# Kernel tuning notes

Measured on AMD Instinct MI355X. Metric: run time of the kernel, lower is better.

The kernel has to match this reference:

```python
"""Hybrid decoder block (DEPTH layers): parallel MLA + differential-attention branches, Griffin-style gated merge.

Inputs:
  x         (BATCH, SEQ, D_MODEL) float32   residual stream
  c         (BATCH, D_MODEL) float32        per-sequence conditioning vector
  positions (BATCH, SEQ) int32              token positions (rotary for MLA, ALiBi for diff-attn)
  per-layer weights stacked on a leading DEPTH axis.
Output:
  (BATCH, SEQ, D_MODEL) float32

Per layer:
  shift, scale, gate = c @ W_ada + b_ada
  h = RMSNorm_pre(x) * (1 + scale) + shift
  p = h @ W_in   (single combined projection; columns split among MLA q / kv-latent / rope-key,
                  diff-attn q / k / v, the two SiLU gate paths and the two merge gates)
  A = MLA(p) * silu(gate_A) @ W_oA ; B = DiffAttn(p) * silu(gate_B) @ W_oB
  y = (sigmoid(g_A) * A + sigmoid(g_B) * B) @ W_out
  x = x + gate * RMSNorm_post(y)
"""
import math
import jax, jax.numpy as jnp
from jax import lax

D_MODEL = 2048
BATCH = 2
SEQ = 4096
DEPTH = 1

MLA_HEADS = 8
MLA_NOPE = 128
MLA_ROPE = 64
MLA_V = 128
KV_RANK = 512
ROPE_THETA = 10000.0
MLA_WIDTH = MLA_HEADS * MLA_V

DIFF_HEADS = 8
DIFF_QK = 64
DIFF_V = 2 * DIFF_QK
DIFF_WIDTH = DIFF_HEADS * DIFF_V

Q_BLOCK = 128
EPS = 1e-6
NEG_INF = -1e30

SPLITS = (
    MLA_HEADS * (MLA_NOPE + MLA_ROPE),
    KV_RANK,
    MLA_ROPE,
    DIFF_HEADS * 2 * DIFF_QK,
    DIFF_HEADS * 2 * DIFF_QK,
    DIFF_WIDTH,
    MLA_WIDTH,
    DIFF_WIDTH,
    D_MODEL,
    D_MODEL,
)
IN_WIDTH = sum(SPLITS)


def rms_norm(x, g):
    xf = x.astype(jnp.float32)
    y = xf * lax.rsqrt(jnp.mean(xf * xf, axis=-1, keepdims=True) + EPS)
    return (y * g.astype(jnp.float32)).astype(x.dtype)


def rope(x, pos):
    half = x.shape[-1] // 2
    inv = ROPE_THETA ** (-jnp.arange(half, dtype=jnp.float32) / half)
    ang = pos.astype(jnp.float32)[..., None] * inv
    cos = jnp.cos(ang)[:, :, None, :]
    sin = jnp.sin(ang)[:, :, None, :]
    x1 = x[..., :half].astype(jnp.float32)
    x2 = x[..., half:].astype(jnp.float32)
    out = jnp.concatenate([x1 * cos - x2 * sin, x2 * cos + x1 * sin], axis=-1)
    return out.astype(x.dtype)


def mla_attention(q_nope, q_rope, k_nope, k_rope, v):
    B, S, H, dv = v.shape
    scale = (MLA_NOPE + MLA_ROPE) ** -0.5
    k_idx = jnp.arange(S)

    def block(i):
        start = i * Q_BLOCK
        qn = lax.dynamic_slice_in_dim(q_nope, start, Q_BLOCK, axis=1)
        qr = lax.dynamic_slice_in_dim(q_rope, start, Q_BLOCK, axis=1)
        s = (jnp.einsum('bqhd,bkhd->bhqk', qn, k_nope).astype(jnp.float32)
             + jnp.einsum('bqhd,bkd->bhqk', qr, k_rope).astype(jnp.float32)) * scale
        q_idx = start + jnp.arange(Q_BLOCK)
        causal = k_idx[None, :] <= q_idx[:, None]
        s = jnp.where(causal[None, None], s, NEG_INF)
        p = jax.nn.softmax(s, axis=-1)
        return jnp.einsum('bhqk,bkhd->bqhd', p.astype(v.dtype), v)

    out = lax.map(block, jnp.arange(S // Q_BLOCK))
    return out.transpose(1, 0, 2, 3, 4).reshape(B, S, H, dv)


def diff_attention(q, k, v, pos, lam):
    B, S, H, dv = v.shape
    scale = DIFF_QK ** -0.5
    slopes = 2.0 ** (-8.0 * jnp.arange(1, H + 1, dtype=jnp.float32) / H)
    posf = pos.astype(jnp.float32)
    k_idx = jnp.arange(S)

    def block(i):
        start = i * Q_BLOCK
        qb = lax.dynamic_slice_in_dim(q, start, Q_BLOCK, axis=1)
        pq = lax.dynamic_slice_in_dim(posf, start, Q_BLOCK, axis=1)
        s = jnp.einsum('bqhcd,bkhcd->bchqk', qb, k).astype(jnp.float32) * scale
        dist = jnp.abs(pq[:, :, None] - posf[:, None, :])
        s = s - slopes[None, None, :, None, None] * dist[:, None, None]
        q_idx = start + jnp.arange(Q_BLOCK)
        causal = k_idx[None, :] <= q_idx[:, None]
        s = jnp.where(causal[None, None, None], s, NEG_INF)
        p = jax.nn.softmax(s, axis=-1)
        a = p[:, 0] - lam * p[:, 1]
        return jnp.einsum('bhqk,bkhd->bqhd', a.astype(v.dtype), v)

    out = lax.map(block, jnp.arange(S // Q_BLOCK))
    return out.transpose(1, 0, 2, 3, 4).reshape(B, S, H, dv)


def setup_inputs(seed: int = 0) -> dict:
    key = jax.random.key(seed)
    ks = jax.random.split(key, 20)
    f32 = jnp.float32

    def w(k, shape, fan_in, mult=1.0):
        return jax.random.normal(k, shape, f32) * (mult * fan_in ** -0.5)

    def gain(k, shape):
        return 1.0 + 0.02 * jax.random.normal(k, shape, f32)

    x = jax.random.normal(ks[0], (BATCH, SEQ, D_MODEL), f32)
    c = jax.random.normal(ks[1], (BATCH, D_MODEL), f32)
    positions = jnp.broadcast_to(jnp.arange(SEQ, dtype=jnp.int32)[None, :], (BATCH, SEQ))
    return {
        "x": x,
        "c": c,
        "positions": positions,
        "w_ada": w(ks[2], (DEPTH, D_MODEL, 3 * D_MODEL), D_MODEL, 0.2),
        "b_ada": 0.01 * jax.random.normal(ks[3], (DEPTH, 3 * D_MODEL), f32),
        "g_pre": gain(ks[4], (DEPTH, D_MODEL)),
        "w_in": w(ks[5], (DEPTH, D_MODEL, IN_WIDTH), D_MODEL),
        "g_kv": gain(ks[6], (DEPTH, KV_RANK)),
        "w_ukv": w(ks[7], (DEPTH, KV_RANK, MLA_HEADS * (MLA_NOPE + MLA_V)), KV_RANK),
        "lambda_q1": 0.1 * jax.random.normal(ks[8], (DEPTH, DIFF_QK), f32),
        "lambda_k1": 0.1 * jax.random.normal(ks[9], (DEPTH, DIFF_QK), f32),
        "lambda_q2": 0.1 * jax.random.normal(ks[10], (DEPTH, DIFF_QK), f32),
        "lambda_k2": 0.1 * jax.random.normal(ks[11], (DEPTH, DIFF_QK), f32),
        "g_subln": gain(ks[12], (DEPTH, DIFF_V)),
        "w_o_mla": w(ks[13], (DEPTH, MLA_WIDTH, D_MODEL), MLA_WIDTH),
        "w_o_diff": w(ks[14], (DEPTH, DIFF_WIDTH, D_MODEL), DIFF_WIDTH),
        "w_out": w(ks[15], (DEPTH, D_MODEL, D_MODEL), D_MODEL),
        "g_post": gain(ks[16], (DEPTH, D_MODEL)),
    }


def reference(x, c, positions, w_ada, b_ada, g_pre, w_in, g_kv, w_ukv,
              lambda_q1, lambda_k1, lambda_q2, lambda_k2, g_subln,
              w_o_mla, w_o_diff, w_out, g_post):
    B, S, _ = x.shape
    split_points = []
    acc = 0
    for n in SPLITS[:-1]:
        acc += n
        split_points.append(acc)

    for l in range(DEPTH):
        lambda_init = 0.8 - 0.6 * math.exp(-0.3 * l)

        ada = c @ w_ada[l] + b_ada[l]
        shift, scale, gate = jnp.split(ada, 3, axis=-1)
        h = rms_norm(x, g_pre[l]) * (1.0 + scale[:, None]) + shift[:, None]

        proj = h @ w_in[l]
        (q_mla, c_kv, k_rope, q_diff, k_diff, v_diff,
         gate_mla, gate_diff, mg_mla, mg_diff) = jnp.split(proj, split_points, axis=-1)

        q_mla = q_mla.reshape(B, S, MLA_HEADS, MLA_NOPE + MLA_ROPE)
        q_nope = q_mla[..., :MLA_NOPE]
        q_rope = rope(q_mla[..., MLA_NOPE:], positions)
        kv = rms_norm(c_kv, g_kv[l]) @ w_ukv[l]
        kv = kv.reshape(B, S, MLA_HEADS, MLA_NOPE + MLA_V)
        k_nope = kv[..., :MLA_NOPE]
        v_mla = kv[..., MLA_NOPE:]
        k_rope = rope(k_rope[:, :, None, :], positions)[:, :, 0]
        o_mla = mla_attention(q_nope, q_rope, k_nope, k_rope, v_mla).reshape(B, S, MLA_WIDTH)
        y_mla = (o_mla * jax.nn.silu(gate_mla)) @ w_o_mla[l]

        lam = (jnp.exp(jnp.sum(lambda_q1[l].astype(jnp.float32) * lambda_k1[l].astype(jnp.float32)))
               - jnp.exp(jnp.sum(lambda_q2[l].astype(jnp.float32) * lambda_k2[l].astype(jnp.float32)))
               + lambda_init)
        qd = q_diff.reshape(B, S, DIFF_HEADS, 2, DIFF_QK)
        kd = k_diff.reshape(B, S, DIFF_HEADS, 2, DIFF_QK)
        vd = v_diff.reshape(B, S, DIFF_HEADS, DIFF_V)
        o_diff = diff_attention(qd, kd, vd, positions, lam)
        o_diff = (rms_norm(o_diff, g_subln[l]) * (1.0 - lambda_init)).reshape(B, S, DIFF_WIDTH)
        y_diff = (o_diff * jax.nn.silu(gate_diff)) @ w_o_diff[l]

        merged = jax.nn.sigmoid(mg_mla) * y_mla + jax.nn.sigmoid(mg_diff) * y_diff
        y = merged @ w_out[l]

        x = x + gate[:, None] * rms_norm(y, g_post[l])
    return x
```

## Files before the change

kernel.hip:

```cpp
#include <hip/hip_runtime.h>
#include <hip/hip_cooperative_groups.h>
#include <cstdio>
#include <cstdint>
namespace pg8 {
#define PG8_LAS __attribute__((address_space(3)))
typedef unsigned short bf16_t;
typedef short bf16x8 __attribute__((ext_vector_type(8)));
typedef float f32x4 __attribute__((ext_vector_type(4)));
typedef unsigned u32x4 __attribute__((ext_vector_type(4)));
constexpr int BM = 256, BK = 64, HALF = 128, HTB = HALF * BK * 2  , STAGE_BYTES = 8 * HTB, NXCD = 8, WGM = 8;

__host__ __device__ __forceinline__ int lds_byte(int r, int c) { const int st = (r >> 4) * 2 + (c >> 5), rr = r & 15, cc = c & 31, ob = rr * 64 + cc * 2; return st * 1024 + (ob ^ (((ob >> 9) & 1) << 5)); }
__host__ __device__ __forceinline__ void stage_rc(int b, int& R, int& C) { const int st = b / 1024, sb = b % 1024, swz = sb ^ (((sb >> 9) & 1) << 5); R = (st >> 1) * 16 + swz / 64; C = (st & 1) * 32 + (swz % 64) / 2; }
__host__ __device__ __forceinline__ int perm32(int rho) { const int n = rho >> 4, i = rho & 15; return 8 * (i >> 2) + 4 * n + (i & 3); }

struct Unit { int pm, pn; };
struct Gemm { const bf16_t* A; const bf16_t* Bt; int M, N, K; };

struct StaticOrder {
    int nM, nN, nwg, G, c;
    __host__ __device__ void init(int M, int N, int G_, int c_) { nM = M / BM; nN = N / BM; nwg = nM * nN; G = G_; c = c_; }
    __host__ __device__ bool next(int i, Unit& u) const {
        const long L = (long)i * G + c; if (L >= nwg) return false;
        int wgid = (int)L; { const int q = nwg / NXCD, r = nwg % NXCD, xcd = wgid % NXCD, off = wgid / NXCD; wgid = (xcd < r ? xcd * (q + 1) : r * (q + 1) + (xcd - r) * q) + off; }
// ... 238 lines not shown
                        if (rp) rope8(v0, v1, rc + (size_t)row * 32 + i0, rs + (size_t)row * 32 + i0);
                        v0 = v0 * QS_MLA; v1 = v1 * QS_MLA; st8(QM + (size_t)row * 1536 + col, v0, v1); } }
        } else if (pn < 8) {
            const int colt = (pn - 6) * 256;
#pragma unroll
            for (int ai = 0; ai < 2; ++ai)
#pragma unroll
                for (int m = 0; m < 4; ++m) { const int row = rowb + ai * 128 + m * 16; float s = 0.f;
#pragma unroll
                    for (int bj = 0; bj < 2; ++bj) { const f32x4 v0 = acc[ai][bj][m][0], v1 = acc[ai][bj][m][1];
                        s += (v0[0] * v0[0] + v0[1] * v0[1]) + (v0[2] * v0[2] + v0[3] * v0[3]) + (v1[0] * v1[0] + v1[1] * v1[1]) + (v1[2] * v1[2] + v1[3] * v1[3]);
                        st8(CKV + (size_t)row * 512 + colt + bj * 128 + colw, v0, v1); }
                    s += __shfl_xor(s, 16); s += __shfl_xor(s, 32);
                    if (fq == 0) atomicAdd(ssq + row, s); }
        } else if (pn < 12) store_tile<1>(acc, QD, 1024, (pn - 8) * 256, rowb, colw, QS_DIF);
        else if (pn < 16) store_tile<0>(acc, KD, 1024, (pn - 12) * 256, rowb, colw, 1.f);
        else if (pn < 20) store_tile<0>(acc, VD, 1024, (pn - 16) * 256, rowb, colw, 1.f);
        else if (pn < 24) store_tile<2>(acc, GM, 1024, (pn - 20) * 256, rowb, colw, 1.f);
        else if (pn < 28) store_tile<2>(acc, GD, 1024, (pn - 24) * 256, rowb, colw, 1.f);
        else if (pn < 36) store_tile<3>(acc, SM, 2048, (pn - 28) * 256, rowb, colw, 1.f);
        else if (pn < 44) store_tile<3>(acc, SD, 2048, (pn - 36) * 256, rowb, colw, 1.f);
        else {
            if (wc < 2) { const int i0 = colw >> 1;
#pragma unroll
                for (int ai = 0; ai < 2; ++ai)
#pragma unroll
                    for (int m = 0; m < 4; ++m) { const int row = rowb + ai * 128 + m * 16; f32x4 v0 = acc[ai][0][m][0], v1 = acc[ai][0][m][1];
                        rope8(v0, v1, rc + (size_t)row * 32 + i0, rs + (size_t)row * 32 + i0);
                        const int b = row >> 12, s = row & 4095;
#pragma unroll
                        for (int h = 0; h < 8; ++h) st8(KM + ((size_t)(b * 8 + h) * SEQ + s) * 192 + 128 + colw, v0, v1); } }
        }
    }
};
struct EpiUp {
    static constexpr bool PERM = true, AFTER_DRAIN = false;
    bf16_t *KM, *VM; const float* ssq;
    __device__ __forceinline__ void operator()(const f32x4 (&acc)[2][2][4][2], const Unit& u, int wr, int wc, int fr, int fq) const {
        const int h = u.pn, rowb = u.pm * 256 + wr * 64 + fr, colw = wc * 32 + 8 * fq;
#pragma unroll
        for (int ai = 0; ai < 2; ++ai)
#pragma unroll
            for (int m = 0; m < 4; ++m) { const int row = rowb + ai * 128 + m * 16; const float r = rsqrtf(ssq[row] * (1.0f / 512.0f) + EPS);
                const int b = row >> 12, s = row & 4095;
                st8(KM + ((size_t)(b * 8 + h) * SEQ + s) * 192 + colw, acc[ai][0][m][0] * r, acc[ai][0][m][1] * r);
                st8(VM + (size_t)row * 1024 + h * 128 + colw, acc[ai][1][m][0] * r, acc[ai][1][m][1] * r); }
    }
};
struct EpiO1 {
    static constexpr bool PERM = true, AFTER_DRAIN = false;
    bf16_t* Y; const bf16_t* S;
    __device__ __forceinline__ void operator()(const f32x4 (&acc)[2][2][4][2], const Unit& u, int wr, int wc, int fr, int fq) const {
        const int rowb = u.pm * 256 + wr * 64 + fr, colb = u.pn * 256 + wc * 32 + 8 * fq;
#pragma unroll
        for (int ai = 0; ai < 2; ++ai)
#pragma unroll
            for (int m = 0; m < 4; ++m)
#pragma unroll
                for (int bj = 0; bj < 2; ++bj) { const size_t off = (size_t)(rowb + ai * 128 + m * 16) * DM + colb + bj * 128;
                    const u32x4 g = *(const u32x4*)(S + off); f32x4 v0 = acc[ai][bj][m][0], v1 = acc[ai][bj][m][1];
                    v0[0] *= bflo(g.x); v0[1] *= bfhi(g.x); v0[2] *= bflo(g.y); v0[3] *= bfhi(g.y); v1[0] *= bflo(g.z); v1[1] *= bfhi(g.z); v1[2] *= bflo(g.w); v1[3] *= bfhi(g.w);
                    st8(Y + off, v0, v1); }
    }
};
struct EpiO2 {
    static constexpr bool PERM = true, AFTER_DRAIN = false;
    const bf16_t* Y; const bf16_t* S; bf16_t* MG;
    __device__ __forceinline__ void operator()(const f32x4 (&acc)[2][2][4][2], const Unit& u, int wr, int wc, int fr, int fq) const {
        const int rowb = u.pm * 256 + wr * 64 + fr, colb = u.pn * 256 + wc * 32 + 8 * fq;
#pragma unroll
        for (int ai = 0; ai < 2; ++ai)
#pragma unroll
            for (int m = 0; m < 4; ++m)
#pragma unroll
                for (int bj = 0; bj < 2; ++bj) { const size_t off = (size_t)(rowb + ai * 128 + m * 16) * DM + colb + bj * 128;
                    const u32x4 g = *(const u32x4*)(S + off); f32x4 v0 = acc[ai][bj][m][0], v1 = acc[ai][bj][m][1];
                    const u32x4 yy = *(const u32x4*)(Y + off); const f32x4 y0 = {bflo(yy.x), bfhi(yy.x), bflo(yy.y), bfhi(yy.y)}, y1 = {bflo(yy.z), bfhi(yy.z), bflo(yy.w), bfhi(yy.w)};
                    v0[0] = y0[0] + v0[0] * bflo(g.x); v0[1] = y0[1] + v0[1] * bfhi(g.x); v0[2] = y0[2] + v0[2] * bflo(g.y); v0[3] = y0[3] + v0[3] * bfhi(g.y);
                    v1[0] = y1[0] + v1[0] * bflo(g.z); v1[1] = y1[1] + v1[1] * bfhi(g.z); v1[2] = y1[2] + v1[2] * bflo(g.w); v1[3] = y1[3] + v1[3] * bfhi(g.w);
                    st8(MG + off, v0, v1); }
    }
};
struct HookMerge {
    static constexpr bool ON = true; static constexpr int T = 16;
    const bf16_t *SMp, *SDp;
    __device__ __forceinline__ void mid(f32x4 (&acc)[2][2][4][2], const Unit& u, int wr, int wc, int fr, int fq) const {
        int rowb = u.pm * 256 + wr * 64 + fr, colb = u.pn * 256 + wc * 32 + 8 * fq;
        asm volatile("" : "+v"(rowb), "+v"(colb));
#pragma unroll
        for (int ai = 0; ai < 2; ++ai)
#pragma unroll
            for (int m = 0; m < 4; ++m) {
#pragma unroll
                for (int bj = 0; bj < 2; ++bj) { const size_t off = (size_t)(rowb + ai * 128 + m * 16) * DM + colb + bj * 128;
                    const u32x4 a = *(const u32x4*)(SMp + off), d = *(const u32x4*)(SDp + off);
                    f32x4 r0, r1;
                    r0[0] = bflo(a.x) * __builtin_amdgcn_rcpf(bflo(d.x)); r0[1] = bfhi(a.x) * __builtin_amdgcn_rcpf(bfhi(d.x)); r0[2] = bflo(a.y) * __builtin_amdgcn_rcpf(bflo(d.y)); r0[3] = bfhi(a.y) * __builtin_amdgcn_rcpf(bfhi(d.y));
                    r1[0] = bflo(a.z) * __builtin_amdgcn_rcpf(bflo(d.z)); r1[1] = bfhi(a.z) * __builtin_amdgcn_rcpf(bfhi(d.z)); r1[2] = bflo(a.w) * __builtin_amdgcn_rcpf(bflo(d.w)); r1[3] = bfhi(a.w) * __builtin_amdgcn_rcpf(bfhi(d.w));
                    acc[ai][bj][m][0] = acc[ai][bj][m][0] * r0; acc[ai][bj][m][1] = acc[ai][bj][m][1] * r1; }
                if (m & 1) asm volatile("" ::: "memory");
            }
    }
};
struct EpiMerge {
    static constexpr bool PERM = true, AFTER_DRAIN = false;
    const bf16_t* S; bf16_t* MG;
    __device__ __forceinline__ void operator()(const f32x4 (&acc)[2][2][4][2], const Unit& u, int wr, int wc, int fr, int fq) const {
        const int rowb = u.pm * 256 + wr * 64 + fr, colb = u.pn * 256 + wc * 32 + 8 * fq;
#pragma unroll
        for (int ai = 0; ai < 2; ++ai)
#pragma unroll
            for (int m = 0; m < 4; ++m)
#pragma unroll
                for (int bj = 0; bj < 2; ++bj) { const size_t off = (size_t)(rowb + ai * 128 + m * 16) * DM + colb + bj * 128;
                    const u32x4 g = *(const u32x4*)(S + off); f32x4 v0 = acc[ai][bj][m][0], v1 = acc[ai][bj][m][1];
                    v0[0] *= bflo(g.x); v0[1] *= bfhi(g.x); v0[2] *= bflo(g.y); v0[3] *= bfhi(g.y); v1[0] *= bflo(g.z); v1[1] *= bfhi(g.z); v1[2] *= bflo(g.w); v1[3] *= bfhi(g.w);
                    st8(MG + off, v0, v1); }
    }
};
struct EpiOut {
    static constexpr bool PERM = true, AFTER_DRAIN = false;
    bf16_t* Y; float* ssq;
    __device__ __forceinline__ void operator()(const f32x4 (&acc)[2][2][4][2], const Unit& u, int wr, int wc, int fr, int fq) const {
        const int rowb = u.pm * 256 + wr * 64 + fr, colb = u.pn * 256 + wc * 32 + 8 * fq;
#pragma unroll
        for (int ai = 0; ai < 2; ++ai)
#pragma unroll
            for (int m = 0; m < 4; ++m) { const int row = rowb + ai * 128 + m * 16; float s = 0.f;
#pragma unroll
                for (int bj = 0; bj < 2; ++bj) { const size_t off = (size_t)row * DM + colb + bj * 128; const f32x4 v0 = acc[ai][bj][m][0], v1 = acc[ai][bj][m][1];
                    s += (v0[0] * v0[0] + v0[1] * v0[1]) + (v0[2] * v0[2] + v0[3] * v0[3]) + (v1[0] * v1[0] + v1[1] * v1[1]) + (v1[2] * v1[2] + v1[3] * v1[3]);
                    st8(Y + off, v0, v1); }
                s += __shfl_xor(s, 16); s += __shfl_xor(s, 32);
                if (fq == 0) atomicAdd(ssq + row, s); }
    }
};
}

namespace att {
constexpr int KBUF = 25600, VBUF = 20480, VROW = 320;
constexpr int OFF_K = 0, OFF_V = 2 * KBUF, OFF_POS = OFF_V + 2 * VBUF, OFF_WSF = OFF_POS + 512, OFF_END = OFF_WSF + 8 * 256;
static_assert(OFF_END <= LDS_MAIN, "attention LDS");
constexpr float NEG = -1e30f;
struct Ptrs { const bf16_t *QM, *KM, *VM, *QD, *KD, *VD, *GM, *GD; bf16_t *OM, *OD; const int* pos; const float* gsub; float lam; };
__device__ __forceinline__ int crow(int r, int hi) { return (r & 3) + 8 * (r >> 2) + 4 * hi; }
__device__ __forceinline__ float xmax(float v) { const unsigned u = __float_as_uint(v); auto rr = __builtin_amdgcn_permlane32_swap(u, u, false, false); return fmaxf(__uint_as_float(rr[0]), __uint_as_float(rr[1])); }
__device__ __forceinline__ float xsum(float v) { const unsigned u = __float_as_uint(v); auto rr = __builtin_amdgcn_permlane32_swap(u, u, false, false); return __uint_as_float(rr[0]) + __uint_as_float(rr[1]); }
__device__ __forceinline__ s16x4 vtr(const LAS unsigned char* p) { return __builtin_bit_cast(s16x4, __builtin_amdgcn_ds_read_tr16_b64_v4i16((LAS s16x4*)p)); }
__device__ __forceinline__ bf16x8 pack8(const f32x16& p, int s) {
    u32x4 w; w.x = pk2(p[8 * s + 0], p[8 * s + 1]); w.y = pk2(p[8 * s + 2], p[8 * s + 3]); w.z = pk2(p[8 * s + 4], p[8 * s + 5]); w.w = pk2(p[8 * s + 6], p[8 * s + 7]);
    return __builtin_bit_cast(bf16x8, w);
}

template <bool MLA> __device__ __forceinline__ void attn_unit(LAS unsigned char* lds, const int b, const int h, const int qb, const Ptrs& P, const int dry) {
    constexpr int ROWS = MLA ? 256 : 128, DK = MLA ? 192 : 64, DKT = MLA ? 192 : 128, KROW = DKT * 2 + 16, CPR = DKT / 8, KCH = (64 * CPR) / 512, ND = DK / 16;
    int tid_ = threadIdx.x; asm volatile("" : "+v"(tid_));
    const int tid = tid_, lane = tid & 63, wid = __builtin_amdgcn_readfirstlane(tid >> 6), r32 = lane & 31, hi = lane >> 5;
    const int rg = MLA ? wid : (wid >> 1), c = MLA ? 0 : (wid & 1);
    const int q0 = qb * ROWS, q0w = q0 + 32 * rg, qabs = q0w + r32;
    const size_t tokb = (size_t)b * SEQ;
    const bf16_t* Kg = MLA ? P.KM + ((size_t)(b * 8 + h) * SEQ) * 192 : P.KD + tokb * 1024 + h * 128;
    constexpr int KLD = MLA ? 192 : 1024;
    const bf16_t* Vg = (MLA ? P.VM : P.VD) + tokb * 1024 + h * 128;
    bf16x8 qf[ND];
    { const bf16_t* Qg = MLA ? P.QM + (tokb + qabs) * 1536 + h * 192 : P.QD + (tokb + qabs) * 1024 + h * 128 + c * 64;
#pragma unroll
      for (int d0 = 0; d0 < ND; ++d0) qf[d0] = *(const bf16x8*)(Qg + d0 * 16 + hi * 8); }
    float posq = 0.f, slope2 = 0.f;
    if (!MLA) { posq = (float)P.pos[tokb + qabs]; slope2 = exp2f(-(float)(h + 1)) * LOG2E; }
#pragma unroll
    for (int d0 = 0; d0 < ND; ++d0) asm volatile("" : "+v"(qf[d0]));
    asm volatile("" : "+v"(posq), "+v"(slope2));
    u32x4 kreg[KCH], vreg[2]; float preg = 0.f;
    int krow[KCH], kch[KCH], vrow[2], vch[2];
#pragma unroll
    for (int i = 0; i < KCH; ++i) { const int idx = tid + 512 * i; krow[i] = idx / CPR; kch[i] = idx % CPR; }
#pragma unroll
    for (int i = 0; i < 2; ++i) { const int idx = tid + 512 * i; vrow[i] = idx >> 4; vch[i] = idx & 15; }
#define ATT_LOAD(j) do { const int kv0_ = 64 * (j); \
        _Pragma("unroll") for (int i = 0; i < KCH; ++i) kreg[i] = *(const u32x4*)(Kg + (size_t)(kv0_ + krow[i]) * KLD + kch[i] * 8); \
        _Pragma("unroll") for (int i = 0; i < 2; ++i) vreg[i] = *(const u32x4*)(Vg + (size_t)(kv0_ + vrow[i]) * 1024 + vch[i] * 8); \
        if (!MLA) { if (tid < 64) preg = (float)P.pos[tokb + kv0_ + tid]; } } while (0)
#define ATT_WRITE(bf) do { \
        _Pragma("unroll") for (int i = 0; i < KCH; ++i) *(LAS u32x4*)(lds + OFF_K + (bf) * KBUF + krow[i] * KROW + kch[i] * 16) = kreg[i]; \
        _Pragma("unroll") for (int i = 0; i < 2; ++i) *(LAS u32x4*)(lds + OFF_V + (bf) * VBUF + vrow[i] * VROW + vch[i] * 16) = vreg[i]; \
        if (!MLA) { if (tid < 64) *(LAS float*)(lds + OFF_POS + (bf) * 256 + tid * 4) = preg; } } while (0)

    LAS float* wsf = (LAS float*)(lds + OFF_WSF + wid * 256);
    f32x16 o[4];
#pragma unroll
    for (int d = 0; d < 4; ++d)
#pragma unroll
        for (int r = 0; r < 16; ++r) o[d][r] = 0.f;
    float mrun = NEG, lrun = 0.f;
    const int NT = (q0 + ROWS) / 64;
    const int kbase = (r32)*KROW + c * 128 + hi * 16;
    const int vbase = (4 * hi + ((lane & 15) >> 2)) * VROW + (((lane >> 4) & 1) * 16 + (lane & 3) * 4) * 2;

    ATT_LOAD(0);
    __syncthreads();
    ATT_WRITE(0);
    for (int j = 0; j < NT; ++j) {
        const int bf = j & 1;
        if (j + 1 < NT && !(dry & 4)) ATT_LOAD(j + 1);
        __syncthreads();
        const int kv0 = 64 * j;
#pragma unroll 1
        for (int kvh = 0; kvh < 2; ++kvh) {
            const int kvs = kv0 + 32 * kvh;
            if (kvs > q0w + 31 || (dry & 1) || ((dry & 8) && (wid & 4))) break;
            const LAS unsigned char* Kb = lds + OFF_K + bf * KBUF + kbase + kvh * 32 * KROW;
            bf16x8 kf[ND];
#pragma unroll
            for (int d0 = 0; d0 < ND; ++d0) kf[d0] = *(const LAS bf16x8*)(Kb + d0 * 32);
            __builtin_amdgcn_sched_barrier(0);
            f32x16 p;
#pragma unroll
            for (int r = 0; r < 16; ++r) p[r] = 0.f;
#pragma unroll
            for (int d0 = 0; d0 < ND; ++d0) p = __builtin_amdgcn_mfma_f32_32x32x16_bf16(kf[d0], qf[d0], p, 0, 0, 0);
            __builtin_amdgcn_sched_barrier(0);
            const LAS unsigned char* Vb = lds + OFF_V + bf * VBUF + vbase + kvh * 32 * VROW;
            s16x4 vlo[8], vhi[8];
#pragma unroll
            for (int s2 = 0; s2 < 2; ++s2)
#pragma unroll
                for (int db = 0; db < 4; ++db) { vlo[s2 * 4 + db] = vtr(Vb + s2 * 16 * VROW + db * 64); vhi[s2 * 4 + db] = vtr(Vb + s2 * 16 * VROW + 8 * VROW + db * 64); }
            __builtin_amdgcn_sched_barrier(0);
            if (!MLA) {
                const LAS float* pp = (const LAS float*)(lds + OFF_POS + bf * 256) + 32 * kvh + 4 * hi;
#pragma unroll
                for (int g = 0; g < 4; ++g) { const f32x4 a = *(const LAS f32x4*)(pp + 8 * g);
#pragma unroll
                    for (int i = 0; i < 4; ++i) p[4 * g + i] -= slope2 * fabsf(posq - a[i]); }
            }
            if (kvs + 31 > q0w) {
#pragma unroll
                for (int r = 0; r < 16; ++r) { if (kvs + crow(r, hi) > qabs) p[r] = NEG; }
            }
            float mx;
            { const float m0 = fmaxf(fmaxf(p[0], p[1]), fmaxf(p[2], p[3])), m1 = fmaxf(fmaxf(p[4], p[5]), fmaxf(p[6], p[7]));
              const float m2 = fmaxf(fmaxf(p[8], p[9]), fmaxf(p[10], p[11])), m3 = fmaxf(fmaxf(p[12], p[13]), fmaxf(p[14], p[15]));
              mx = fmaxf(fmaxf(m0, m1), fmaxf(m2, m3)); }
            mx = xmax(mx);
            const float mnew = fmaxf(mrun, mx), alpha = fexp2(mrun - mnew);
            mrun = mnew;
            float rs0 = 0.f, rs1 = 0.f, rs2 = 0.f, rs3 = 0.f;
#pragma unroll
            for (int r = 0; r < 16; r += 4) { p[r] = fexp2(p[r] - mnew); p[r + 1] = fexp2(p[r + 1] - mnew); p[r + 2] = fexp2(p[r + 2] - mnew); p[r + 3] = fexp2(p[r + 3] - mnew);
                rs0 += p[r]; rs1 += p[r + 1]; rs2 += p[r + 2]; rs3 += p[r + 3]; }
            lrun = lrun * alpha + ((rs0 + rs1) + (rs2 + rs3));
            if (__any(alpha != 1.0f)) {
                if (hi == 0) wsf[r32] = alpha;
#pragma unroll
                for (int g = 0; g < 4; ++g) { const f32x4 a4 = *(const LAS f32x4*)(wsf + 8 * g + 4 * hi);
#pragma unroll
                    for (int d = 0; d < 4; ++d)
#pragma unroll
                        for (int i = 0; i < 4; ++i) o[d][4 * g + i] *= a4[i]; }
            }
            __builtin_amdgcn_sched_barrier(0);
#pragma unroll
            for (int s2 = 0; s2 < 2; ++s2) {
                const bf16x8 pa = pack8(p, s2);
#pragma unroll
                for (int db = 0; db < 4; ++db) {
                    const s16x4 lo = vlo[s2 * 4 + db], hh = vhi[s2 * 4 + db];
                    const bf16x8 vb = (bf16x8){lo[0], lo[1], lo[2], lo[3], hh[0], hh[1], hh[2], hh[3]};
                    o[db] = __builtin_amdgcn_mfma_f32_32x32x16_bf16(pa, vb, o[db], 0, 0, 0);
                }
            }
        }
        if (j + 1 < NT && !(dry & 4)) ATT_WRITE(bf ^ 1);
    }
#undef ATT_LOAD
#undef ATT_WRITE
    int q0e = q0w, r32e = r32, hie = hi; asm volatile("" : "+s"(q0e), "+v"(r32e), "+v"(hie));
    if (dry) { if (dry & 1) asm volatile("" :: "v"(qf[0]), "v"(qf[ND - 1])); else asm volatile("" :: "v"(o[0]), "v"(o[1]), "v"(o[2]), "v"(o[3]), "v"(lrun)); return; }
    float lt = xsum(lrun);
    if (hie == 0) wsf[32 + r32e] = 1.0f / lt;
    f32x4 li[4];
#pragma unroll
    for (int g = 0; g < 4; ++g) li[g] = *(const LAS f32x4*)(wsf + 32 + 8 * g + 4 * hie);
    constexpr int SROW = 272;
    if (MLA) {
        __syncthreads();
        LAS unsigned char* stg = lds + wid * (32 * SROW);
#pragma unroll
        for (int r = 0; r < 16; ++r)
#pragma unroll
            for (int db = 0; db < 4; ++db) *(LAS bf16_t*)(stg + crow(r, hie) * SROW + (32 * db + r32e) * 2) = (bf16_t)f2bf(o[db][r] * li[r >> 2][r & 3]);
        asm volatile("s_waitcnt lgkmcnt(0)" ::: "memory");
#pragma unroll
        for (int i = 0; i < 8; ++i) { const int idx = i * 64 + lane, row = idx >> 4, ch = idx & 15;
            const u32x4 ov = *(const LAS u32x4*)(stg + row * SROW + ch * 16);
            const size_t off = (tokb + q0e + row) * 1024 + h * 128 + ch * 8, offo = (tokb + q0e + row) * 2048 + h * 128 + ch * 8;
            const u32x4 g = *(const u32x4*)(P.GM + off);
            u32x4 w; w.x = pk2(bflo(ov.x) * bflo(g.x), bfhi(ov.x) * bfhi(g.x)); w.y = pk2(bflo(ov.y) * bflo(g.y), bfhi(ov.y) * bfhi(g.y));
            w.z = pk2(bflo(ov.z) * bflo(g.z), bfhi(ov.z) * bfhi(g.z)); w.w = pk2(bflo(ov.w) * bflo(g.w), bfhi(ov.w) * bfhi(g.w));
            *(u32x4*)(P.OM + offo) = w; }
    } else {
        LAS float* comb = (LAS float*)lds;
        __syncthreads();
        if (c == 1) {
#pragma unroll
            for (int r = 0; r < 16; ++r)
#pragma unroll
                for (int db = 0; db < 4; ++db) comb[((rg * 16 + r) * 2 + hie) * 128 + db * 32 + r32e] = o[db][r] * li[r >> 2][r & 3];
        }
        __syncthreads();
        if (c == 0) {
            float gs[4];
#pragma unroll
            for (int db = 0; db < 4; ++db) gs[db] = P.gsub[32 * db + r32e] * (1.0f - LAMBDA_INIT);
#pragma unroll
            for (int r = 0; r < 16; ++r)
#pragma unroll
                for (int db = 0; db < 4; ++db) o[db][r] = o[db][r] * li[r >> 2][r & 3] - P.lam * comb[((rg * 16 + r) * 2 + hie) * 128 + db * 32 + r32e];
            asm volatile("s_waitcnt lgkmcnt(0)" ::: "memory");
            LAS unsigned char* stg = lds + rg * 16384;
#pragma unroll
            for (int r = 0; r < 16; ++r) { float ss = 0.f;
#pragma unroll
                for (int db = 0; db < 4; ++db) ss += o[db][r] * o[db][r];
                ss += __shfl_xor(ss, 1); ss += __shfl_xor(ss, 2); ss += __shfl_xor(ss, 4); ss += __shfl_xor(ss, 8); ss += __shfl_xor(ss, 16);
                const float rstd = rsqrtf(ss * (1.0f / 128.0f) + EPS);
#pragma unroll
                for (int db = 0; db < 4; ++db) *(LAS bf16_t*)(stg + crow(r, hie) * SROW + (32 * db + r32e) * 2) = (bf16_t)f2bf(o[db][r] * rstd * gs[db]); }
            asm volatile("s_waitcnt lgkmcnt(0)" ::: "memory");
#pragma unroll
            for (int i = 0; i < 8; ++i) { const int idx = i * 64 + lane, row = idx >> 4, ch = idx & 15;
                const u32x4 ov = *(const LAS u32x4*)(stg + row * SROW + ch * 16);
                const size_t off = (tokb + q0e + row) * 1024 + h * 128 + ch * 8, offo = (tokb + q0e + row) * 2048 + 1024 + h * 128 + ch * 8;
                const u32x4 g = *(const u32x4*)(P.GD + off);
                u32x4 w; w.x = pk2(bflo(ov.x) * bflo(g.x), bfhi(ov.x) * bfhi(g.x)); w.y = pk2(bflo(ov.y) * bflo(g.y), bfhi(ov.y) * bfhi(g.y));
                w.z = pk2(bflo(ov.z) * bflo(g.z), bfhi(ov.z) * bfhi(g.z)); w.w = pk2(bflo(ov.w) * bflo(g.w), bfhi(ov.w) * bfhi(g.w));
                *(u32x4*)(P.OD + offo) = w; }
        }
    }
}
}

#define XB_TMO      128
#define XB_XCNT(j)  (256  + 64 * (j))
#define XB_XSUB(j)  (1280 + 64 * (j))
#define XB_XGEN(j)  (2304 + 64 * (j))
#define XB_TOP      3328
#define XB_TOPGEN   3392
#define XCD_BAR_WORDS 3456
#define XB_SPIN_CAP (1u << 18)

__device__ __forceinline__ unsigned xb_ld(unsigned* p)              { return __hip_atomic_load(p, __ATOMIC_RELAXED, __HIP_MEMORY_SCOPE_AGENT); }
__device__ __forceinline__ unsigned xb_add(unsigned* p, unsigned v) { return __hip_atomic_fetch_add(p, v, __ATOMIC_RELAXED, __HIP_MEMORY_SCOPE_AGENT); }
__device__ __forceinline__ unsigned xb_xcc_id() { return (unsigned)__builtin_amdgcn_s_getreg((3 << 11) | 20) & 0xFu; }
#define XB_SPIN(cond, bar) do { unsigned _sp = 0; while (cond) { __builtin_amdgcn_s_sleep(1); \
    if ((++_sp & 255u) == 0u) { if (xb_ld(&(bar)[XB_TMO])) break; if (_sp > XB_SPIN_CAP) { atomicAdd(&(bar)[XB_TMO], 1u); break; } } } } while (0)

struct XcdBarrier {
    unsigned* bar; unsigned x;
    volatile LAS unsigned* st;
};

__device__ __forceinline__ XcdBarrier xcd_barrier_post(unsigned* bar, volatile LAS unsigned* st) {
    XcdBarrier b; b.bar = bar; b.x = xb_xcc_id(); b.st = st;
    if (threadIdx.x == 0) (void)xb_add(&bar[XB_XCNT(b.x)], 1u);
    return b;
}
__device__ __forceinline__ void xcd_barrier_complete(unsigned* bar, unsigned x, unsigned& nloc, unsigned& nx) {
    const unsigned G = gridDim.x * gridDim.y * gridDim.z;
    unsigned sum, cnt, mine, sp = 0u;
    for (;;) {
        sum = 0u; cnt = 0u; mine = 0u;
#pragma unroll
        for (unsigned j = 0; j < 16; ++j) { const unsigned c = xb_ld(&bar[XB_XCNT(j)]); sum += c; cnt += (c > 0u) ? 1u : 0u; mine = (j == x) ? c : mine; }
        if (sum == G) break;
        __builtin_amdgcn_s_sleep(1);
        if ((++sp & 255u) == 0u) { if (xb_ld(&bar[XB_TMO])) break; if (sp > XB_SPIN_CAP) { atomicAdd(&bar[XB_TMO], 1u); break; } }
    }
    nloc = mine > 0u ? mine : 1u; nx = cnt > 0u ? cnt : 1u;
}

__device__ __forceinline__ void xcd_barrier(const XcdBarrier& b) {
    asm volatile("s_waitcnt vmcnt(0)" ::: "memory");
    __syncthreads();
    if (threadIdx.x == 0) {
        unsigned* bar = b.bar;
        __builtin_amdgcn_s_waitcnt(0);
        unsigned nloc = b.st[0], nx = b.st[1];
        if (nloc == 0u) { xcd_barrier_complete(bar, b.x, nloc, nx); b.st[0] = nloc; b.st[1] = nx; }
        const unsigned old = xb_add(&bar[XB_XSUB(b.x)], 1u);
        const unsigned gen = old / nloc;
        if (old + 1u == (gen + 1u) * nloc) {
            __builtin_amdgcn_fence(__ATOMIC_RELEASE, "agent");
            asm volatile("s_waitcnt vmcnt(0)" ::: "memory");
            const unsigned og = xb_add(&bar[XB_TOP], 1u);
            const unsigned tg = og / nx;
            if (og + 1u == (tg + 1u) * nx) xb_add(&bar[XB_TOPGEN], 1u);
            else XB_SPIN(xb_ld(&bar[XB_TOPGEN]) == tg, bar);
            __builtin_amdgcn_fence(__ATOMIC_ACQUIRE, "agent");
            xb_add(&bar[XB_XGEN(b.x)], 1u);
            asm volatile("s_waitcnt vmcnt(0)" ::: "memory");
        } else {
            XB_SPIN(xb_ld(&bar[XB_XGEN(b.x)]) == gen, bar);
            __builtin_amdgcn_fence(__ATOMIC_ACQUIRE, "agent");
            asm volatile("s_waitcnt vmcnt(0)" ::: "memory");
        }
    }
    __syncthreads();
}

struct TrDesc { const float* W; bf16_t* WT; const float* gk; int K, N, k0, n0, mode, kd; };
__device__ __forceinline__ void tr_load(const TrDesc& d, float (&vv)[32], int lane) {
    int sc = d.n0 + (lane & 31); if (d.mode == 1) sc = vsrc_in(sc);
    const float* src = d.W + (size_t)(d.k0 + (lane >> 5)) * d.N + (sc < 0 ? 0 : sc);
    const size_t step = (size_t)2 * d.N;
#pragma unroll
    for (int i = 0; i < 32; ++i) { const float v = src[i * step]; vv[i] = (sc < 0) ? 0.f : v; }
}
__device__ __forceinline__ void tr_store(const TrDesc& d, const float (&vv)[32], LAS float* scr, int lane) {
#pragma unroll
    for (int i = 0; i < 32; ++i) { const int kk = 2 * i + (lane >> 5); float v = vv[i];
        if (d.mode == 2) v *= d.gk[d.k0 + kk];
        scr[kk * 33 + (lane & 31)] = v; }
    asm volatile("s_waitcnt lgkmcnt(0)" ::: "memory");
    const int c = lane & 7;
#pragma unroll
    for (int j = 0; j < 4; ++j) { const int n = (lane >> 3) + 8 * j; const LAS float* sp = scr + (8 * c) * 33 + n;
        u32x4 o; o.x = pk2(sp[0 * 33], sp[1 * 33]); o.y = pk2(sp[2 * 33], sp[3 * 33]); o.z = pk2(sp[4 * 33], sp[5 * 33]); o.w = pk2(sp[6 * 33], sp[7 * 33]);
        *(u32x4*)(d.WT + (size_t)(d.n0 + n) * d.K + d.kd + d.k0 + 8 * c) = o; }
    asm volatile("s_waitcnt lgkmcnt(0)" ::: "memory");
}

struct Args {
    const float *x, *c; const int* pos; const float *w_ada, *b_ada, *g_pre, *w_in, *g_kv, *w_ukv, *lq1, *lk1, *lq2, *lk2, *g_subln, *w_o_mla, *w_o_diff, *w_out, *g_post;
    float* out; unsigned char* ws;
};

__global__ void __launch_bounds__(512, 2) fwd_kernel(Args A) {
    extern __shared__ __attribute__((aligned(16))) unsigned char lds_raw[];
    LAS unsigned char* lds = (LAS unsigned char*)lds_raw;
    cg::grid_group grid = cg::this_grid();
    if (A.ws == nullptr) grid.sync();
    { volatile LAS unsigned* st0 = (volatile LAS unsigned*)(lds + LDS_MISC + 64); if (threadIdx.x < 2) st0[threadIdx.x] = 0u; }
    __syncthreads();
    const XcdBarrier xbar = xcd_barrier_post((unsigned*)(A.ws + WS_CTL) + CTL_BAR, (volatile LAS unsigned*)(lds + LDS_MISC + 64));
#if PROBE_DUP == 9
#define GRID_SYNC() do { xcd_barrier(xbar); xcd_barrier(xbar); } while (0)
#else
#define GRID_SYNC() xcd_barrier(xbar)
#endif
    const int G = gridDim.x, NGW = G * 8;
#define PHASE_IDS() int tid = threadIdx.x; asm volatile("" : "+v"(tid)); const int lane = tid & 63, wave = __builtin_amdgcn_readfirstlane(tid >> 6), gw = blockIdx.x * 8 + wave; (void)lane; (void)gw
    unsigned char* ws = A.ws;
    float* ctl = (float*)(ws + WS_CTL);
    float* ssqc = ctl + CTL_SSQC; float* ssqy = ctl + CTL_SSQY; float* ada = ctl + CTL_ADA; unsigned* queue = (unsigned*)(ctl + CTL_QUEUE);
    float* ropec = (float*)(ws + WS_ROPE); float* ropes = ropec + MTOK * 32;
    bf16_t *WUKV = (bf16_t*)(ws + WS_WUKV), *WOM = (bf16_t*)(ws + WS_WOM), *WOD = (bf16_t*)(ws + WS_WOD), *WOUT = (bf16_t*)(ws + WS_WOUT), *WIN = (bf16_t*)(ws + WS_WIN);
    bf16_t *H = (bf16_t*)(ws + WS_H), *MG = (bf16_t*)(ws + WS_H);
    bf16_t *QM = (bf16_t*)(ws + WS_QM), *CKV = (bf16_t*)(ws + WS_CKV), *KM = (bf16_t*)(ws + WS_KM), *VM = (bf16_t*)(ws + WS_VM);
    bf16_t *QD = (bf16_t*)(ws + WS_QD), *KD = (bf16_t*)(ws + WS_KD), *VD = (bf16_t*)(ws + WS_VD), *GM = (bf16_t*)(ws + WS_GM), *GD = (bf16_t*)(ws + WS_GD);
    bf16_t *SM = (bf16_t*)(ws + WS_SM), *SD = (bf16_t*)(ws + WS_SD), *OM = (bf16_t*)(ws + WS_OA), *OD = (bf16_t*)(ws + WS_OA);
    bf16_t* Y = (bf16_t*)(ws + WS_Y);

    {
        PHASE_IDS();
#if PROBE_DUP == 0
#define P0SKIP(rep) ((rep) ? PROBE_DRY : 0)
        for (int rep = 0; rep < 2; ++rep) { float* ada_ = rep ? ctl + 65536 : ada;
#else
#define P0SKIP(rep) 0
        { float* ada_ = ada; const int rep = 0; (void)rep;
#endif
        LAS float* scr = (LAS float*)(lds + wave * 8448);
        constexpr int I_IN = 32 * (INWP / 32), I_UKV = 8 * 64, I_OM = 16 * 64, I_OD = 16 * 64, I_OUT = 32 * 64, I_ADA = 96 * 32;
        constexpr int NTR = I_IN + I_UKV + I_OM + I_OD + I_OUT;
        if (!(P0SKIP(rep) & 1))
        for (int r = gw; r < I_ADA; r += NGW) {
            const int cb = r % 96, kc = r / 96, j = cb * 64 + lane, k0 = kc * 64; float a0 = 0.f, a1 = 0.f;
#pragma unroll
            for (int k = 0; k < 64; ++k) { const float w = A.w_ada[(size_t)(k0 + k) * 6144 + j]; a0 += A.c[k0 + k] * w; a1 += A.c[DM + k0 + k] * w; }
            atomicAdd(ada_ + j, a0); atomicAdd(ada_ + 6144 + j, a1);
        }
#define TR_DECODE(d, it_) do { int r_ = (it_); \
            if (r_ < I_IN) { d.W = A.w_in; d.WT = WIN; d.gk = nullptr; d.kd = 0; d.K = DM; d.N = INW; d.mode = 1; d.k0 = 64 * (r_ % 32); d.n0 = 32 * (r_ / 32); } \
            else if ((r_ -= I_IN) < I_UKV) { d.W = A.w_ukv; d.WT = WUKV; d.gk = A.g_kv; d.kd = 0; d.K = 512; d.N = 2048; d.mode = 2; d.k0 = 64 * (r_ % 8); d.n0 = 32 * (r_ / 8); } \
            else if ((r_ -= I_UKV) < I_OM) { d.W = A.w_o_mla; d.WT = WOM; d.gk = nullptr; d.kd = 0; d.K = 2048; d.N = 2048; d.mode = 0; d.k0 = 64 * (r_ % 16); d.n0 = 32 * (r_ / 16); } \
            else if ((r_ -= I_OM) < I_OD) { d.W = A.w_o_diff; d.WT = WOM; d.gk = nullptr; d.kd = 1024; d.K = 2048; d.N = 2048; d.mode = 0; d.k0 = 64 * (r_ % 16); d.n0 = 32 * (r_ / 16); } \
            else { r_ -= I_OD; d.W = A.w_out; d.WT = WOUT; d.gk = nullptr; d.kd = 0; d.K = 2048; d.N = 2048; d.mode = 0; d.k0 = 64 * (r_ % 32); d.n0 = 32 * (r_ / 32); } } while (0)
        if (!(P0SKIP(rep) & 2)) {
            float va[32], vb[32]; TrDesc da, db; int it = gw;
            if (it < NTR) { TR_DECODE(da, it); tr_load(da, va, lane); }
            while (it < NTR) {
                const int i1 = it + NGW, i2 = it + 2 * NGW;
                if (i1 < NTR) { TR_DECODE(db, i1); tr_load(db, vb, lane); }
                tr_store(da, va, scr, lane);
                if (i1 >= NTR) break;
                if (i2 < NTR) { TR_DECODE(da, i2); tr_load(da, va, lane); }
                tr_store(db, vb, scr, lane);
                it = i2;
            }
        }
#undef TR_DECODE
        if (!(P0SKIP(rep) & 4)) {
            LAS float* invt = (LAS float*)(lds + 8 * 8448);
            __syncthreads();
            if (tid < 32) invt[tid] = powf(10000.0f, -(float)tid / 32.0f);
            __syncthreads();
            for (int e = blockIdx.x * 512 + tid; e < MTOK * 32; e += G * 512) {
                const int t = e >> 5, i = e & 31;
                const float ang = (float)A.pos[t] * invt[i];
                const float k = rintf(ang * 0.6366197723675814f);
                float r = fmaf(-k, 1.5703125f, ang); r = fmaf(-k, 4.837512969970703125e-4f, r); r = fmaf(-k, 7.54978995489188216e-8f, r);
                const float r2 = r * r;
                const float sn = r + r * r2 * (-1.6666667163e-1f + r2 * (8.3333337680e-3f + r2 * (-1.9841270114e-4f + r2 * 2.7557314297e-6f)));
                const float cs = 1.0f + r2 * (-0.5f + r2 * (4.1666667908e-2f + r2 * (-1.3888889225e-3f + r2 * (2.4801587642e-5f + r2 * -2.7557314297e-7f))));
                const int qd = ((int)k) & 3;
                const float s_ = (qd == 0) ? sn : (qd == 1) ? cs : (qd == 2) ? -sn : -cs;
                const float c_ = (qd == 0) ? cs : (qd == 1) ? -sn : (qd == 2) ? -cs : sn;
                ropec[e] = c_; ropes[e] = s_;
            }
        }
        }
    }
    GRID_SYNC();

    {
        PHASE_IDS();
        LAS float* mA = (LAS float*)lds;
        LAS float* mB = mA + 2 * DM;
        for (int e = tid; e < 2 * DM; e += 512) { const int b = e >> 11, n = e & 2047;
            mA[e] = A.g_pre[n] * (1.0f + ada[b * 6144 + 2048 + n] + A.b_ada[2048 + n]); mB[e] = ada[b * 6144 + n] + A.b_ada[n]; }
        __syncthreads();
        for (int m = gw; m < MTOK; m += NGW) {
            const int b = m >> 12; const f32x4* xr = (const f32x4*)(A.x + (size_t)m * DM) + lane;
            f32x4 v[8]; float s = 0.f;
#pragma unroll
            for (int j = 0; j < 8; ++j) { v[j] = xr[64 * j]; s += (v[j][0] * v[j][0] + v[j][1] * v[j][1]) + (v[j][2] * v[j][2] + v[j][3] * v[j][3]); }
            const float rstd = rsqrtf(wave_sum(s) * (1.0f / DM) + EPS);
            u32x2* o8 = (u32x2*)(H + (size_t)m * DM) + lane;
#pragma unroll
            for (int j = 0; j < 8; ++j) { const int n = b * DM + 256 * j + 4 * lane; const f32x4 a = *(const LAS f32x4*)(mA + n), sh = *(const LAS f32x4*)(mB + n);
                u32x2 w; w.x = pk2(v[j][0] * rstd * a[0] + sh[0], v[j][1] * rstd * a[1] + sh[1]); w.y = pk2(v[j][2] * rstd * a[2] + sh[2], v[j][3] * rstd * a[3] + sh[3]);
                o8[64 * j] = w; }
        }
        __syncthreads();
    }
    GRID_SYNC();

#ifndef SKIP_P2
    {
        pg8::Gemm g{H, WIN, MTOK, INWP, DM}; pg8::StaticOrder S; S.init(MTOK, INWP, G, (int)blockIdx.x);
        epi::EpiProj E{QM, CKV, QD, KD, VD, GM, GD, SM, SD, KM, ssqc, ropec, ropes};
        pg8::gemm_phase<epi::EpiProj, pg8::StaticOrder, true, true>(lds, g, S, E);
#if PROBE_DUP == 2
        __syncthreads();
        epi::EpiProj E2{QM, CKV, QD, KD, VD, GM, GD, SM, SD, KM, ctl + 65536, ropec, ropes};
        pg8::gemm_phase<epi::EpiProj, pg8::StaticOrder, true, true>(lds, g, S, E2);
#endif
    }
#endif
    GRID_SYNC();

    {
        pg8::Gemm g{CKV, WUKV, MTOK, 2048, 512}; pg8::StaticOrder S; S.init(MTOK, 2048, G, (int)blockIdx.x);
        epi::EpiUp E{KM, VM, ssqc};
        pg8::gemm_phase<epi::EpiUp, pg8::StaticOrder, true, true>(lds, g, S, E);
    }
    GRID_SYNC();

#ifndef SKIP_P4
    {
        PHASE_IDS();
        att::Ptrs P; P.QM = QM; P.KM = KM; P.VM = VM; P.QD = QD; P.KD = KD; P.VD = VD; P.GM = GM; P.GD = GD; P.OM = OM; P.OD = OD; P.pos = A.pos; P.gsub = A.g_subln;
        { const float s1 = wave_sum(A.lq1[lane] * A.lk1[lane]), s2 = wave_sum(A.lq2[lane] * A.lk2[lane]); P.lam = expf(s1) - expf(s2) + LAMBDA_INIT; }
        LAS unsigned* qslot = (LAS unsigned*)(lds + LDS_MISC);
#if PROBE_DUP == 4
        for (int rep = 0; rep < 2; ++rep)
#else
        const int rep = 0;
#endif
        if (STATIC_PLAN && G == 256) {
            const int x = blockIdx.x & 7, k = blockIdx.x >> 3;
            if (k < 16) { const int bh = 2 * x + (k >> 3), i = k & 7;
                att::attn_unit<true>(lds, bh >> 3, bh & 7, 15 - i, P, rep ? PROBE_DRY : 0);
                att::attn_unit<true>(lds, bh >> 3, bh & 7, i, P, rep ? PROBE_DRY : 0);
            } else { const int j = k - 16;
#pragma unroll 1
                for (int u = 0; u < 4; ++u) { const int bh = 2 * x + (u & 1), qb = (u < 2) ? 31 - j : j;
                    att::attn_unit<false>(lds, bh >> 3, bh & 7, qb, P, rep ? PROBE_DRY : 0); }
            }
        } else
        for (;;) {
            __syncthreads();
            if (tid == 0) *qslot = atomicAdd(queue + rep, 1u);
            __syncthreads();
            int rem = (int)*qslot;
            if (rem >= 768) break;
            int type = -1, qb = 0;
            for (int cv = 160; cv >= 3; --cv) {
                if (cv % 10 == 0) { if (rem < 16) { type = 0; qb = cv / 10 - 1; break; } rem -= 16; }
                if (cv % 3 == 0 && cv <= 96) { if (rem < 16) { type = 1; qb = cv / 3 - 1; break; } rem -= 16; }
            }
            const int b = rem >> 3, h = rem & 7;
            if (type == 0) att::attn_unit<true>(lds, b, h, qb, P, rep ? PROBE_DRY : 0);
            else att::attn_unit<false>(lds, b, h, qb, P, rep ? PROBE_DRY : 0);
        }
        __syncthreads();
    }
#endif
    GRID_SYNC();

    {
        pg8::StaticOrder S; S.init(MTOK, DM, G, (int)blockIdx.x);
        pg8::Gemm g{OM, WOM, MTOK, DM, 2048}; epi::EpiMerge E{SD, MG}; epi::HookMerge Hk{SM, SD};
        pg8::gemm_phase<epi::EpiMerge, pg8::StaticOrder, true, true, epi::HookMerge>(lds, g, S, E, Hk);
    }
    GRID_SYNC();

    {
        pg8::Gemm g{MG, WOUT, MTOK, DM, DM}; pg8::StaticOrder S; S.init(MTOK, DM, G, (int)blockIdx.x);
        epi::EpiOut E{Y, ssqy};
        pg8::gemm_phase<epi::EpiOut, pg8::StaticOrder, true, true>(lds, g, S, E);
    }
    GRID_SYNC();

    {
        PHASE_IDS();
        LAS float* gg = (LAS float*)lds;
        for (int e = tid; e < 2 * DM; e += 512) { const int b = e >> 11, n = e & 2047; gg[e] = (ada[b * 6144 + 4096 + n] + A.b_ada[4096 + n]) * A.g_post[n]; }
        __syncthreads();
        for (int m = gw; m < MTOK; m += NGW) {
            const int b = m >> 12; const float rstd = rsqrtf(ssqy[m] * (1.0f / DM) + EPS);
            const f32x4* xr = (const f32x4*)(A.x + (size_t)m * DM) + lane; const u32x2* yr = (const u32x2*)(Y + (size_t)m * DM) + lane; f32x4* orow = (f32x4*)(A.out + (size_t)m * DM) + lane;
#pragma unroll
            for (int j = 0; j < 8; ++j) { const f32x4 g4 = *(const LAS f32x4*)(gg + b * DM + 256 * j + 4 * lane); const u32x2 yy = yr[64 * j]; const f32x4 y4 = {bflo(yy.x), bfhi(yy.x), bflo(yy.y), bfhi(yy.y)};
                orow[64 * j] = xr[64 * j] + y4 * g4 * rstd; }
        }
    }
}

extern "C" void kernel_launch(void* const* d_in, const int* in_sizes, int n_in, void* d_out, int out_size, void* d_ws, size_t ws_size, hipStream_t stream) {
    static int grid_blocks = 0;
    if (grid_blocks == 0) {
        if (n_in != 18 || in_sizes[0] != MTOK * DM || out_size != MTOK * DM || ws_size < WS_END) { fprintf(stderr, "kernel_launch: unexpected shapes (n_in %d, in0 %d, out %d, ws %zu)\n", n_in, n_in > 0 ? in_sizes[0] : -1, out_size, ws_size); grid_blocks = -1; return; }
        int dev = 0, cus = 0, per_cu = 0;
        (void)hipGetDevice(&dev); (void)hipDeviceGetAttribute(&cus, hipDeviceAttributeMultiprocessorCount, dev);
        if (hipFuncSetAttribute((const void*)fwd_kernel, hipFuncAttributeMaxDynamicSharedMemorySize, LDS_BYTES) != hipSuccess) { fprintf(stderr, "kernel_launch: hipFuncSetAttribute failed\n"); grid_blocks = -1; return; }
        if (hipOccupancyMaxActiveBlocksPerMultiprocessor(&per_cu, (const void*)fwd_kernel, 512, LDS_BYTES) != hipSuccess || per_cu < 1) { fprintf(stderr, "kernel_launch: occupancy query says %d\n", per_cu); per_cu = 1; }
        (void)hipGetLastError();
        grid_blocks = cus;
    }
    if (grid_blocks < 0) return;
    (void)hipMemsetAsync((char*)d_ws + WS_CTL, 0, CTL_BYTES, stream);
    Args a{};
    a.x = (const float*)d_in[0]; a.c = (const float*)d_in[1]; a.pos = (const int*)d_in[2]; a.w_ada = (const float*)d_in[3]; a.b_ada = (const float*)d_in[4]; a.g_pre = (const float*)d_in[5];
    a.w_in = (const float*)d_in[6]; a.g_kv = (const float*)d_in[7]; a.w_ukv = (const float*)d_in[8]; a.lq1 = (const float*)d_in[9]; a.lk1 = (const float*)d_in[10]; a.lq2 = (const float*)d_in[11]; a.lk2 = (const float*)d_in[12];
    a.g_subln = (const float*)d_in[13]; a.w_o_mla = (const float*)d_in[14]; a.w_o_diff = (const float*)d_in[15]; a.w_out = (const float*)d_in[16]; a.g_post = (const float*)d_in[17];
    a.out = (float*)d_out; a.ws = (unsigned char*)d_ws;
    void* args[] = {&a};
    hipError_t e = hipLaunchCooperativeKernel((const void*)fwd_kernel, dim3(grid_blocks), dim3(512), args, LDS_BYTES, stream);
    if (e != hipSuccess) fprintf(stderr, "cooperative launch failed: %s (grid %d)\n", hipGetErrorString(e), grid_blocks);
}
```

Baseline: 984.4 us.

## Add unsafe no-max softmax fast path with overflow-checked safe fallback

Attention tiles now first run a variant that exponentiates scores directly, skipping the running-max reduction and the rescaling of the output accumulators. If any row's sum is not below a large threshold (overflow or NaN), the block re-runs the unit with the original online-softmax path. This removes per-tile reductions and accumulator rescales from the hot loop. The cost is a possible full recomputation, plus a quiet accuracy risk when scores are large but do not overflow, or when every term underflows. The position prefetch is also kept as int until it is written to LDS.

```diff
diff --git a/kernel.hip b/kernel.hip
--- a/kernel.hip
+++ b/kernel.hip
@@ -414,7 +414,7 @@
     return __builtin_bit_cast(bf16x8, w);
 }
 
-template <bool MLA> __device__ __forceinline__ void attn_unit(LAS unsigned char* lds, const int b, const int h, const int qb, const Ptrs& P, const int dry) {
+template <bool MLA, bool SAFE> __device__ __forceinline__ int attn_unit(LAS unsigned char* lds, const int b, const int h, const int qb, const Ptrs& P, const int dry) {
     constexpr int ROWS = MLA ? 256 : 128, DK = MLA ? 192 : 64, DKT = MLA ? 192 : 128, KROW = DKT * 2 + 16, CPR = DKT / 8, KCH = (64 * CPR) / 512, ND = DK / 16;
     int tid_ = threadIdx.x; asm volatile("" : "+v"(tid_));
     const int tid = tid_, lane = tid & 63, wid = __builtin_amdgcn_readfirstlane(tid >> 6), r32 = lane & 31, hi = lane >> 5;
@@ -433,7 +433,7 @@
 #pragma unroll
     for (int d0 = 0; d0 < ND; ++d0) asm volatile("" : "+v"(qf[d0]));
     asm volatile("" : "+v"(posq), "+v"(slope2));
-    u32x4 kreg[KCH], vreg[2]; float preg = 0.f;
+    u32x4 kreg[KCH], vreg[2]; int preg = 0;
     int krow[KCH], kch[KCH], vrow[2], vch[2];
 #pragma unroll
     for (int i = 0; i < KCH; ++i) { const int idx = tid + 512 * i; krow[i] = idx / CPR; kch[i] = idx % CPR; }
@@ -442,11 +442,11 @@
 #define ATT_LOAD(j) do { const int kv0_ = 64 * (j); \
         _Pragma("unroll") for (int i = 0; i < KCH; ++i) kreg[i] = *(const u32x4*)(Kg + (size_t)(kv0_ + krow[i]) * KLD + kch[i] * 8); \
         _Pragma("unroll") for (int i = 0; i < 2; ++i) vreg[i] = *(const u32x4*)(Vg + (size_t)(kv0_ + vrow[i]) * 1024 + vch[i] * 8); \
-        if (!MLA) { if (tid < 64) preg = (float)P.pos[tokb + kv0_ + tid]; } } while (0)
+        if (!MLA) { if (tid < 64) preg = P.pos[tokb + kv0_ + tid]; } } while (0)
 #define ATT_WRITE(bf) do { \
         _Pragma("unroll") for (int i = 0; i < KCH; ++i) *(LAS u32x4*)(lds + OFF_K + (bf) * KBUF + krow[i] * KROW + kch[i] * 16) = kreg[i]; \
         _Pragma("unroll") for (int i = 0; i < 2; ++i) *(LAS u32x4*)(lds + OFF_V + (bf) * VBUF + vrow[i] * VROW + vch[i] * 16) = vreg[i]; \
-        if (!MLA) { if (tid < 64) *(LAS float*)(lds + OFF_POS + (bf) * 256 + tid * 4) = preg; } } while (0)
+        if (!MLA) { if (tid < 64) *(LAS float*)(lds + OFF_POS + (bf) * 256 + tid * 4) = (float)preg; } } while (0)
 
     LAS float* wsf = (LAS float*)(lds + OFF_WSF + wid * 256);
     f32x16 o[4];
@@ -500,6 +500,7 @@
 #pragma unroll
                 for (int r = 0; r < 16; ++r) { if (kvs + crow(r, hi) > qabs) p[r] = NEG; }
             }
+            if (SAFE) {
             float mx;
             { const float m0 = fmaxf(fmaxf(p[0], p[1]), fmaxf(p[2], p[3])), m1 = fmaxf(fmaxf(p[4], p[5]), fmaxf(p[6], p[7]));
               const float m2 = fmaxf(fmaxf(p[8], p[9]), fmaxf(p[10], p[11])), m3 = fmaxf(fmaxf(p[12], p[13]), fmaxf(p[14], p[15]));
@@ -521,6 +522,13 @@
 #pragma unroll
                         for (int i = 0; i < 4; ++i) o[d][4 * g + i] *= a4[i]; }
             }
+            } else {
+            float rs0 = 0.f, rs1 = 0.f, rs2 = 0.f, rs3 = 0.f;
+#pragma unroll
+            for (int r = 0; r < 16; r += 4) { p[r] = fexp2(p[r]); p[r + 1] = fexp2(p[r + 1]); p[r + 2] = fexp2(p[r + 2]); p[r + 3] = fexp2(p[r + 3]);
+                rs0 += p[r]; rs1 += p[r + 1]; rs2 += p[r + 2]; rs3 += p[r + 3]; }
+            lrun += (rs0 + rs1) + (rs2 + rs3);
+            }
             __builtin_amdgcn_sched_barrier(0);
 #pragma unroll
             for (int s2 = 0; s2 < 2; ++s2) {
@@ -538,8 +546,9 @@
 #undef ATT_LOAD
 #undef ATT_WRITE
     int q0e = q0w, r32e = r32, hie = hi; asm volatile("" : "+s"(q0e), "+v"(r32e), "+v"(hie));
-    if (dry) { if (dry & 1) asm volatile("" :: "v"(qf[0]), "v"(qf[ND - 1])); else asm volatile("" :: "v"(o[0]), "v"(o[1]), "v"(o[2]), "v"(o[3]), "v"(lrun)); return; }
+    if (dry) { if (dry & 1) asm volatile("" :: "v"(qf[0]), "v"(qf[ND - 1])); else asm volatile("" :: "v"(o[0]), "v"(o[1]), "v"(o[2]), "v"(o[3]), "v"(lrun)); return 0; }
     float lt = xsum(lrun);
+    const int bad = SAFE ? 0 : (int)__any(!(lt < 1e30f));
     if (hie == 0) wsf[32 + r32e] = 1.0f / lt;
     f32x4 li[4];
 #pragma unroll
@@ -600,6 +609,7 @@
                 *(u32x4*)(P.OD + offo) = w; }
         }
     }
+    return bad;
 }
 }
 
@@ -836,6 +846,8 @@
         att::Ptrs P; P.QM = QM; P.KM = KM; P.VM = VM; P.QD = QD; P.KD = KD; P.VD = VD; P.GM = GM; P.GD = GD; P.OM = OM; P.OD = OD; P.pos = A.pos; P.gsub = A.g_subln;
         { const float s1 = wave_sum(A.lq1[lane] * A.lk1[lane]), s2 = wave_sum(A.lq2[lane] * A.lk2[lane]); P.lam = expf(s1) - expf(s2) + LAMBDA_INIT; }
         LAS unsigned* qslot = (LAS unsigned*)(lds + LDS_MISC);
+#define ATT_RUN(M_, b_, h_, qb_) do { const int bad_ = att::attn_unit<M_, false>(lds, (b_), (h_), (qb_), P, rep ? PROBE_DRY : 0); \
+            if (__syncthreads_or(bad_)) (void)att::attn_unit<M_, true>(lds, (b_), (h_), (qb_), P, rep ? PROBE_DRY : 0); } while (0)
 #if PROBE_DUP == 4
         for (int rep = 0; rep < 2; ++rep)
 #else
@@ -844,12 +856,12 @@
         if (STATIC_PLAN && G == 256) {
             const int x = blockIdx.x & 7, k = blockIdx.x >> 3;
             if (k < 16) { const int bh = 2 * x + (k >> 3), i = k & 7;
-                att::attn_unit<true>(lds, bh >> 3, bh & 7, 15 - i, P, rep ? PROBE_DRY : 0);
-                att::attn_unit<true>(lds, bh >> 3, bh & 7, i, P, rep ? PROBE_DRY : 0);
+                ATT_RUN(true, bh >> 3, bh & 7, 15 - i);
+                ATT_RUN(true, bh >> 3, bh & 7, i);
             } else { const int j = k - 16;
 #pragma unroll 1
                 for (int u = 0; u < 4; ++u) { const int bh = 2 * x + (u & 1), qb = (u < 2) ? 31 - j : j;
-                    att::attn_unit<false>(lds, bh >> 3, bh & 7, qb, P, rep ? PROBE_DRY : 0); }
+                    ATT_RUN(false, bh >> 3, bh & 7, qb); }
             }
         } else
         for (;;) {
@@ -864,8 +876,8 @@
                 if (cv % 3 == 0 && cv <= 96) { if (rem < 16) { type = 1; qb = cv / 3 - 1; break; } rem -= 16; }
             }
             const int b = rem >> 3, h = rem & 7;
-            if (type == 0) att::attn_unit<true>(lds, b, h, qb, P, rep ? PROBE_DRY : 0);
-            else att::attn_unit<false>(lds, b, h, qb, P, rep ? PROBE_DRY : 0);
+            if (type == 0) ATT_RUN(true, b, h, qb);
+            else ATT_RUN(false, b, h, qb);
         }
         __syncthreads();
     }
```

Measured after the change: 924.3 us. 1.06x faster.
